# Performance work log

Hardware: AMD Instinct MI355X
Metric: run time of the kernel (lower is better)

Reference implementation:

```python
"""Hybrid bidirectional encoder trunk: DEPTH layers of a Hymba-style parallel-head-group block.

Per layer (pre-RMSNorm everywhere, plain residual adds):
  x = x + 1/2 * SwiGLU_1(RMSNorm(x))                       (macaron first half-step FFN)
  h = RMSNorm(x); [q|k|v|u] = h @ W_in                    (one combined input projection)
  a = windowed GQA(q,k,v) over |i-j|<=128 with per-head sink logit and shared T5 relative bias
  s = GLU(GELU(S5_fwd(u) + S5_bwd(u) + D*u))               (bidirectional complex-diagonal MIMO SSM)
  x = x + concat(RMSNorm(a), RMSNorm(s)) @ W_out          (one output projection)
  x = x + 1/2 * SwiGLU_2(RMSNorm(x))                       (macaron second half-step FFN)
Final RMSNorm.
Input x: (BATCH, SEQ, D_MODEL) float32. Output: (BATCH, SEQ, D_MODEL).
"""
import math
import jax, jax.numpy as jnp
from jax import lax

D_MODEL = 1024
BATCH = 8
SEQ = 4096
DEPTH = 4

D_MIX = D_MODEL
N_HEADS = 8
N_KV_HEADS = 2
HEAD_DIM = 64
D_ATTN = N_HEADS * HEAD_DIM
D_KV = N_KV_HEADS * HEAD_DIM
D_SSM = D_MIX - D_ATTN
SSM_GROUP = 16
N_SSM_GROUPS = D_SSM // SSM_GROUP
SSM_STATE = 64
N_DIR = 2
WINDOW = 128
BLOCK = 128
N_BUCKETS = 32
MAX_DISTANCE = 128
D_FF = 2816
D_IN = D_ATTN + 2 * D_KV + D_SSM
EPS = 1e-6
NEG_INF = -1e30


def rms_norm(x, g):
    xf = x.astype(jnp.float32)
    y = xf * lax.rsqrt(jnp.mean(xf * xf, axis=-1, keepdims=True) + EPS)
    return (y * g.astype(jnp.float32)).astype(x.dtype)


def swiglu(x, w_gate, w_up, w_down):
    return (jax.nn.silu(x @ w_gate) * (x @ w_up)) @ w_down


def t5_bucket(rel):
    """Bidirectional T5 bucket of rel = key_pos - query_pos (int32 array)."""
    half = N_BUCKETS // 2
    max_exact = half // 2
    ret = jnp.where(rel > 0, half, 0)
    n = jnp.abs(rel)
    nf = jnp.maximum(n, 1).astype(jnp.float32)
    large = max_exact + (jnp.log(nf / max_exact) / math.log(MAX_DISTANCE / max_exact)
                         * (half - max_exact)).astype(jnp.int32)
    large = jnp.minimum(large, half - 1)
    return ret + jnp.where(n < max_exact, n, large)


def banded_attention(q, k, v, sink, bias):
    """q: (B,L,H,Dh); k,v: (B,L,KV,Dh); sink: (H,); bias: (H,BLOCK,3*BLOCK). Returns (B,L,D_ATTN)."""
    b, l = q.shape[0], q.shape[1]
    nb = l // BLOCK
    grp = N_HEADS // N_KV_HEADS
    qb = q.reshape(b, nb, BLOCK, N_KV_HEADS, grp, HEAD_DIM)

    def windows(t):
        tb = t.reshape(b, nb, BLOCK, N_KV_HEADS, HEAD_DIM)
        pad = jnp.pad(tb, ((0, 0), (1, 1), (0, 0), (0, 0), (0, 0)))
        return jnp.concatenate([pad[:, :-2], pad[:, 1:-1], pad[:, 2:]], axis=2)

    kw, vw = windows(k), windows(v)
    s = jnp.einsum('bnqkgd,bnskd->bnkgqs', qb, kw).astype(jnp.float32) * (HEAD_DIM ** -0.5)
    s = s + bias.astype(jnp.float32).reshape(N_KV_HEADS, grp, BLOCK, 3 * BLOCK)
    qpos = jnp.arange(BLOCK)[:, None]
    kpos = jnp.arange(3 * BLOCK)[None, :] - BLOCK
    in_band = jnp.abs(kpos - qpos) <= WINDOW
    kabs = jnp.arange(nb)[:, None] * BLOCK + kpos
    k_valid = (kabs >= 0) & (kabs < l)
    mask = in_band[None] & k_valid[:, None, :]
    s = jnp.where(mask[None, :, None, None], s, NEG_INF)
    sink_b = sink.astype(jnp.float32).reshape(N_KV_HEADS, grp, 1, 1)
    m = jnp.maximum(jnp.max(s, axis=-1, keepdims=True), sink_b)
    p = jnp.exp(s - m)
    denom = jnp.sum(p, axis=-1, keepdims=True) + jnp.exp(sink_b - m)
    p = (p / denom).astype(v.dtype)
    o = jnp.einsum('bnkgqs,bnskd->bnqkgd', p, vw)
    return o.reshape(b, l, D_ATTN)


def _scan_combine(e1, e2):
    a1r, a1i, b1r, b1i = e1
    a2r, a2i, b2r, b2i = e2
    return (a2r * a1r - a2i * a1i,
            a2r * a1i + a2i * a1r,
            a2r * b1r - a2i * b1i + b2r,
            a2r * b1i + a2i * b1r + b2i)


def s5_direction(u, a_re, a_im, log_dt, b_re, b_im, c_re, c_im, reverse):
    """u: (B,L,G,H) f32; a: (G,P); log_dt: (G,); b: (G,P,H); c: (G,H,P). Returns Re(C state): (B,L,G,H)."""
    dt = jnp.exp(log_dt)[:, None]
    mag = jnp.exp(dt * a_re)
    ab_re = mag * jnp.cos(dt * a_im)
    ab_im = mag * jnp.sin(dt * a_im)
    den = a_re * a_re + a_im * a_im
    nr, ni = ab_re - 1.0, ab_im
    k_re = (nr * a_re + ni * a_im) / den
    k_im = (ni * a_re - nr * a_im) / den
    bb_re = k_re[..., None] * b_re - k_im[..., None] * b_im
    bb_im = k_re[..., None] * b_im + k_im[..., None] * b_re
    x_re = jnp.einsum('blgh,gph->blgp', u, bb_re)
    x_im = jnp.einsum('blgh,gph->blgp', u, bb_im)
    shape = x_re.shape
    elems = (jnp.broadcast_to(ab_re, shape), jnp.broadcast_to(ab_im, shape), x_re, x_im)
    _, _, s_re, s_im = lax.associative_scan(_scan_combine, elems, reverse=reverse, axis=1)
    return jnp.einsum('blgp,ghp->blgh', s_re, c_re) - jnp.einsum('blgp,ghp->blgh', s_im, c_im)


def s5_mixer(u, a_re, a_im, log_dt, b_re, b_im, c_re, c_im, d, w_glu, b_glu):
    """u: (B,L,D_SSM). Direction-stacked params have leading dim 2 (fwd, bwd). Returns (B,L,D_SSM)."""
    bsz, l = u.shape[0], u.shape[1]
    f32 = jnp.float32
    uf = u.astype(f32)
    ug = uf.reshape(bsz, l, N_SSM_GROUPS, SSM_GROUP)
    y = jnp.zeros_like(ug)
    for di, rev in ((0, False), (1, True)):
        y = y + s5_direction(ug, a_re[di].astype(f32), a_im[di].astype(f32), log_dt[di].astype(f32),
                             b_re[di].astype(f32), b_im[di].astype(f32),
                             c_re[di].astype(f32), c_im[di].astype(f32), rev)
    y = y.reshape(bsz, l, D_SSM) + d.astype(f32) * uf
    z = jax.nn.gelu(y)
    out = z * jax.nn.sigmoid(z @ w_glu.astype(f32) + b_glu.astype(f32))
    return out.astype(u.dtype)


def setup_inputs(seed: int = 0) -> dict:
    key = jax.random.key(seed)
    ks = iter(jax.random.split(key, 40))
    f32 = jnp.float32

    def nrm(shape, scale):
        return jax.random.normal(next(ks), shape, f32) * scale

    def gain(shape):
        return 1.0 + 0.02 * jax.random.normal(next(ks), shape, f32)

    L, D, G, P, H = DEPTH, D_MODEL, N_SSM_GROUPS, SSM_STATE, SSM_GROUP
    a_re_init = -0.5 * jnp.ones((L, N_DIR, G, P), f32)
    a_im_init = jnp.broadcast_to(jnp.pi * jnp.arange(P, dtype=f32), (L, N_DIR, G, P))
    return {
        "x": nrm((BATCH, SEQ, D), 1.0),
        "rel_bias_table": nrm((N_BUCKETS, N_HEADS), 0.5),
        "ffn1_norm": gain((L, D)),
        "ffn1_w_gate": nrm((L, D, D_FF), D ** -0.5),
        "ffn1_w_up": nrm((L, D, D_FF), D ** -0.5),
        "ffn1_w_down": nrm((L, D_FF, D), D_FF ** -0.5),
        "mix_norm": gain((L, D)),
        "w_in": nrm((L, D, D_IN), D ** -0.5),
        "attn_sink": nrm((L, N_HEADS), 0.5),
        "ssm_a_re": a_re_init - 0.02 * jnp.abs(jax.random.normal(next(ks), (L, N_DIR, G, P), f32)),
        "ssm_a_im": a_im_init + 0.01 * jax.random.normal(next(ks), (L, N_DIR, G, P), f32),
        "ssm_log_dt": jax.random.uniform(next(ks), (L, N_DIR, G), f32, math.log(1e-3), math.log(1e-1)),
        "ssm_b_re": nrm((L, N_DIR, G, P, H), (2.0 * H) ** -0.5),
        "ssm_b_im": nrm((L, N_DIR, G, P, H), (2.0 * H) ** -0.5),
        "ssm_c_re": nrm((L, N_DIR, G, H, P), (2.0 * P) ** -0.5),
        "ssm_c_im": nrm((L, N_DIR, G, H, P), (2.0 * P) ** -0.5),
        "ssm_d": nrm((L, D_SSM), 1.0),
        "ssm_w_glu": nrm((L, D_SSM, D_SSM), D_SSM ** -0.5),
        "ssm_b_glu": nrm((L, D_SSM), 0.01),
        "attn_out_norm": gain((L, D_ATTN)),
        "ssm_out_norm": gain((L, D_SSM)),
        "w_out": nrm((L, D_MIX, D), D_MIX ** -0.5),
        "ffn2_norm": gain((L, D)),
        "ffn2_w_gate": nrm((L, D, D_FF), D ** -0.5),
        "ffn2_w_up": nrm((L, D, D_FF), D ** -0.5),
        "ffn2_w_down": nrm((L, D_FF, D), D_FF ** -0.5),
        "final_norm": gain((D,)),
    }


def reference(x, rel_bias_table, ffn1_norm, ffn1_w_gate, ffn1_w_up, ffn1_w_down, mix_norm, w_in,
              attn_sink, ssm_a_re, ssm_a_im, ssm_log_dt, ssm_b_re, ssm_b_im, ssm_c_re, ssm_c_im,
              ssm_d, ssm_w_glu, ssm_b_glu, attn_out_norm, ssm_out_norm, w_out, ffn2_norm,
              ffn2_w_gate, ffn2_w_up, ffn2_w_down, final_norm):
    bsz, l = x.shape[0], x.shape[1]
    rel = (jnp.arange(3 * BLOCK)[None, :] - BLOCK) - jnp.arange(BLOCK)[:, None]
    bias = jnp.transpose(rel_bias_table[t5_bucket(rel)], (2, 0, 1))
    split_pts = [D_ATTN, D_ATTN + D_KV, D_ATTN + 2 * D_KV]
    for i in range(DEPTH):
        x = x + 0.5 * swiglu(rms_norm(x, ffn1_norm[i]), ffn1_w_gate[i], ffn1_w_up[i], ffn1_w_down[i])
        h = rms_norm(x, mix_norm[i])
        proj = h @ w_in[i]
        q, k, v, u = jnp.split(proj, split_pts, axis=-1)
        attn = banded_attention(q.reshape(bsz, l, N_HEADS, HEAD_DIM),
                                k.reshape(bsz, l, N_KV_HEADS, HEAD_DIM),
                                v.reshape(bsz, l, N_KV_HEADS, HEAD_DIM),
                                attn_sink[i], bias)
        ssm = s5_mixer(u, ssm_a_re[i], ssm_a_im[i], ssm_log_dt[i], ssm_b_re[i], ssm_b_im[i],
                       ssm_c_re[i], ssm_c_im[i], ssm_d[i], ssm_w_glu[i], ssm_b_glu[i])
        mixed = jnp.concatenate([rms_norm(attn, attn_out_norm[i]), rms_norm(ssm, ssm_out_norm[i])], axis=-1)
        x = x + mixed @ w_out[i]
        x = x + 0.5 * swiglu(rms_norm(x, ffn2_norm[i]), ffn2_w_gate[i], ffn2_w_up[i], ffn2_w_down[i])
    return rms_norm(x, final_norm)
```

## Files before the change

### kernel.hip

```cpp
#include <hip/hip_runtime.h>
#include <hip/hip_cooperative_groups.h>
#include <cstdio>
#include <cstdint>
namespace cg = cooperative_groups;
namespace pg8 {
#define PG8_LAS __attribute__((address_space(3)))
typedef unsigned short bf16_t;
typedef short bf16x8 __attribute__((ext_vector_type(8)));
typedef float f32x4 __attribute__((ext_vector_type(4)));
typedef unsigned u32x4 __attribute__((ext_vector_type(4)));
constexpr int BM = 256, BK = 64, HALF = 128, HTB = HALF * BK * 2  , STAGE_BYTES = 8 * HTB, NXCD = 8, WGM = 8;

__host__ __device__ __forceinline__ int lds_byte(int r, int c) { const int st = (r >> 4) * 2 + (c >> 5), rr = r & 15, cc = c & 31, ob = rr * 64 + cc * 2; return st * 1024 + (ob ^ (((ob >> 9) & 1) << 5)); }
__host__ __device__ __forceinline__ void stage_rc(int b, int& R, int& C) { const int st = b / 1024, sb = b % 1024, swz = sb ^ (((sb >> 9) & 1) << 5); R = (st >> 1) * 16 + swz / 64; C = (st & 1) * 32 + (swz % 64) / 2; }
__host__ __device__ __forceinline__ int perm32(int rho) { const int n = rho >> 4, i = rho & 15; return 8 * (i >> 2) + 4 * n + (i & 3); }

struct Unit { int pm, pn; };
struct Gemm { const bf16_t* A; const bf16_t* Bt; int M, N, K; };

struct StaticOrder {
    int nM, nN, nwg, G, c;
    __host__ __device__ void init(int M, int N, int G_, int c_) { nM = M / BM; nN = N / BM; nwg = nM * nN; G = G_; c = c_; }
    __host__ __device__ bool next(int i, Unit& u) const {
        const long L = (long)i * G + c; if (L >= nwg) return false;
        int wgid = (int)L; { const int q = nwg / NXCD, r = nwg % NXCD, xcd = wgid % NXCD, off = wgid / NXCD; wgid = (xcd < r ? xcd * (q + 1) : r * (q + 1) + (xcd - r) * q) + off; }
        const int nig = WGM * nN, gid = wgid / nig, fm = gid * WGM, gsz = (nM - fm) < WGM ? (nM - fm) : WGM;
        u.pm = fm + ((wgid % nig) % gsz); u.pn = (wgid % nig) / gsz; return true;
    }
    __device__ __forceinline__ void a_ready(const Unit&) const {}
    __device__ __forceinline__ void done(const Unit&) const {}
};

typedef float f32x2 __attribute__((ext_vector_type(2)));
typedef __bf16 bf16x2_t __attribute__((ext_vector_type(2)));
__device__ __forceinline__ unsigned cvt_pk_bf16(float lo, float hi) { const f32x2 v = {lo, hi}; return __builtin_bit_cast(unsigned, __builtin_convertvector(v, bf16x2_t)); }
typedef unsigned u32x2 __attribute__((ext_vector_type(2)));
constexpr float RMS_EPS = 1e-6f;
__device__ __forceinline__ float bf_lo(unsigned w) { return __uint_as_float(w << 16); }
__device__ __forceinline__ float bf_hi(unsigned w) { return __uint_as_float(w & 0xffff0000u); }
__device__ __forceinline__ float fast_sigmoid(float v) { return __builtin_amdgcn_rcpf(1.0f + __builtin_amdgcn_exp2f(-1.4426950408889634f * v)); }
__device__ __forceinline__ float row_rstd16(const float* ssq, int row, int fq) {
    const f32x4 v = *(const f32x4*)(ssq + ((size_t)fq * 32768 + row) * 4);
    float s = (v[0] + v[1]) + (v[2] + v[3]);
    s += __shfl_xor(s, 16); s += __shfl_xor(s, 32);
    return __builtin_amdgcn_rsqf(s * (1.0f / 1024.0f) + RMS_EPS);
}
__device__ __forceinline__ float row_rstd8(const float* ssq2, int row, int fq) {
    const f32x2 v = *(const f32x2*)(ssq2 + ((size_t)(fq & 1) * 32768 + row) * 4 + 2 * (fq >> 1));
    float s = v[0] + v[1];
    s += __shfl_xor(s, 16); s += __shfl_xor(s, 32);
    return __builtin_amdgcn_rsqf(s * (1.0f / 512.0f) + RMS_EPS);
}

struct EpiSwiGLU {
    static constexpr bool PERM = true, AFTER_DRAIN = false, MIDK = false;
    bf16_t* H; const float* ssq;
    __device__ __forceinline__ void operator()(const f32x4 (&acc)[2][2][4][2], const Unit& u, int wr, int wc, int fr, int fq) const {
        const int row0 = u.pm * BM + wr * 64 + fr, hc = u.pn * 128 + wc * 32 + 8 * fq;
        float rsv[8];
#pragma unroll
        for (int i = 0; i < 8; ++i) rsv[i] = row_rstd16(ssq, row0 + (i >> 2) * HALF + (i & 3) * 16, fq);
#pragma unroll
        for (int ai = 0; ai < 2; ++ai)
#pragma unroll
            for (int m = 0; m < 4; ++m) {
                const int row = row0 + ai * HALF + m * 16;
                const float rs = rsv[ai * 4 + m];
                float o[8];
#pragma unroll
                for (int n = 0; n < 2; ++n)
#pragma unroll
                    for (int j = 0; j < 4; ++j) { const float g = acc[ai][0][m][n][j] * rs, up = acc[ai][1][m][n][j] * rs; o[4 * n + j] = g * fast_sigmoid(g) * up; }
                u32x4 w; w.x = cvt_pk_bf16(o[0], o[1]); w.y = cvt_pk_bf16(o[2], o[3]); w.z = cvt_pk_bf16(o[4], o[5]); w.w = cvt_pk_bf16(o[6], o[7]);
                *(u32x4*)(H + (size_t)row * 2816 + hc) = w;
            }
    }
};

template <bool ROWSCALE> struct EpiResid {
    static constexpr bool PERM = true, AFTER_DRAIN = false, MIDK = false;
    bf16_t* xb; float* ssq; const float* ssq2; float scale;
    __device__ __forceinline__ void operator()(const f32x4 (&acc)[2][2][4][2], const Unit& u, int wr, int wc, int fr, int fq) const {
        const int row0 = u.pm * BM + wr * 64 + fr, col0 = u.pn * BM + wc * 32 + 8 * fq;
        float scv[8];
#pragma unroll
        for (int i = 0; i < 8; ++i) scv[i] = ROWSCALE ? row_rstd8(ssq2, row0 + (i >> 2) * HALF + (i & 3) * 16, fq) : scale;
#pragma unroll
        for (int ai = 0; ai < 2; ++ai) {
            u32x4 xv[4][2];
#pragma unroll
            for (int m = 0; m < 4; ++m)
#pragma unroll
                for (int bj = 0; bj < 2; ++bj) xv[m][bj] = *(const u32x4*)(xb + (size_t)(row0 + ai * HALF + m * 16) * 1024 + col0 + bj * HALF);
#pragma unroll
            for (int m = 0; m < 4; ++m) {
                const int row = row0 + ai * HALF + m * 16;
                const float sc = scv[ai * 4 + m];
                float ss = 0.f;
#pragma unroll
                for (int bj = 0; bj < 2; ++bj) {
                    const u32x4 xw = xv[m][bj]; const f32x4 a0 = acc[ai][bj][m][0] * sc, a1 = acc[ai][bj][m][1] * sc;
                    float o[8];
                    o[0] = bf_lo(xw.x) + a0[0]; o[1] = bf_hi(xw.x) + a0[1]; o[2] = bf_lo(xw.y) + a0[2]; o[3] = bf_hi(xw.y) + a0[3];
                    o[4] = bf_lo(xw.z) + a1[0]; o[5] = bf_hi(xw.z) + a1[1]; o[6] = bf_lo(xw.w) + a1[2]; o[7] = bf_hi(xw.w) + a1[3];
#pragma unroll
                    for (int j = 0; j < 8; ++j) ss += o[j] * o[j];
                    u32x4 w; w.x = cvt_pk_bf16(o[0], o[1]); w.y = cvt_pk_bf16(o[2], o[3]); w.z = cvt_pk_bf16(o[4], o[5]); w.w = cvt_pk_bf16(o[6], o[7]);
                    *(u32x4*)(xb + (size_t)row * 1024 + col0 + bj * HALF) = w;
                }
                ss += __shfl_xor(ss, 16); ss += __shfl_xor(ss, 32); if (fq == 0) ssq[((size_t)u.pn * 32768 + row) * 4 + wc] = ss;
            }
        }
    }
};

struct EpiProj {
    static constexpr bool PERM = true, AFTER_DRAIN = false, MIDK = false;
    bf16_t* proj; bf16_t* vT; const float* ssq;
    __device__ __forceinline__ void operator()(const f32x4 (&acc)[2][2][4][2], const Unit& u, int wr, int wc, int fr, int fq) const {
        const int row0 = u.pm * BM + wr * 64 + fr;
        float rsv[8];
#pragma unroll
        for (int i = 0; i < 8; ++i) rsv[i] = row_rstd16(ssq, row0 + (i >> 2) * HALF + (i & 3) * 16, fq);
#pragma unroll
        for (int ai = 0; ai < 2; ++ai)
#pragma unroll
            for (int m = 0; m < 4; ++m) {
                const int row = row0 + ai * HALF + m * 16;
                const float rs = rsv[ai * 4 + m];
#pragma unroll
                for (int bj = 0; bj < 2; ++bj) {
                    const f32x4 v0 = acc[ai][bj][m][0] * rs, v1 = acc[ai][bj][m][1] * rs;
                    u32x4 w; w.x = cvt_pk_bf16(v0[0], v0[1]); w.y = cvt_pk_bf16(v0[2], v0[3]); w.z = cvt_pk_bf16(v1[0], v1[1]); w.w = cvt_pk_bf16(v1[2], v1[3]);
                    if (u.pn == 2 && bj == 1) {
                        const int vc = wc * 32 + 8 * fq, b = row >> 12, t = row & 4095;
                        bf16_t* dst = vT + ((size_t)(b * 2 + (vc >> 6)) * 64 + (vc & 63)) * 4096 + t;
                        dst[0 * 4096] = (bf16_t)(w.x & 0xffffu); dst[1 * 4096] = (bf16_t)(w.x >> 16);
                        dst[2 * 4096] = (bf16_t)(w.y & 0xffffu); dst[3 * 4096] = (bf16_t)(w.y >> 16);
                        dst[4 * 4096] = (bf16_t)(w.z & 0xffffu); dst[5 * 4096] = (bf16_t)(w.z >> 16);
                        dst[6 * 4096] = (bf16_t)(w.w & 0xffffu); dst[7 * 4096] = (bf16_t)(w.w >> 16);
                    } else {
                        *(u32x4*)(proj + (size_t)row * 1280 + u.pn * BM + bj * HALF + wc * 32 + 8 * fq) = w;
                    }
                }
            }
    }
};

struct EpiGlu {
    static constexpr bool PERM = true, AFTER_DRAIN = false, MIDK = false;
    const bf16_t* z; bf16_t* s; const float* bglu; float* ssq2;
    __device__ __forceinline__ void operator()(const f32x4 (&acc)[2][2][4][2], const Unit& u, int wr, int wc, int fr, int fq) const {
        const int row0 = u.pm * BM + wr * 64 + fr;
#pragma unroll
        for (int ai = 0; ai < 2; ++ai)
// ... 273 lines not shown
        const float* x = INP(0); bf16* xb = (bf16*)(WSPTR() + WS_XB); float* ssq = (float*)(WSPTR() + WS_SSQ);
        for (int m = gw; m < NT; m += NGW) {
            const f32x4* xr = (const f32x4*)(x + (size_t)m * DM) + lane; u32x2* brow = (u32x2*)(xb + (size_t)m * DM) + lane;
            float s = 0.f;
#pragma unroll
            for (int j = 0; j < 4; ++j) { const f32x4 v = xr[64 * j]; u32x2 w; w.x = pk2(v[0], v[1]); w.y = pk2(v[2], v[3]); brow[64 * j] = w; s += (v[0] * v[0] + v[1] * v[1]) + (v[2] * v[2] + v[3] * v[3]); }
            s = wave_sum(s);
            if (lane < 16) ssq[((size_t)(lane >> 2) * NT + m) * 4 + (lane & 3)] = (lane == 0) ? s : 0.f;
        }
    }
    {
        f32x2* AB = (f32x2*)(WSPTR() + WS_ABAR); f32x2* AP = (f32x2*)(WSPTR() + WS_APOW); bf16* BB = (bf16*)(WSPTR() + WS_BB); bf16* CC = (bf16*)(WSPTR() + WS_CC);
        for (int cb = gw; cb < NLAYER * 2 * 32; cb += NGW) {
            const int p = lane;
            const float dt = __expf(INP(11)[cb]);
            const float are = INP(9)[cb * 64 + p], aim = INP(10)[cb * 64 + p];
            const float mag = __expf(dt * are); float sn, cs; sincos_rr(dt * aim, sn, cs);
            const float abr = mag * cs, abi = mag * sn;
            const float den = are * are + aim * aim, nr = abr - 1.0f, ni = abi;
            const float kr = (nr * are + ni * aim) / den, ki = (ni * are - nr * aim) / den;
            AB[cb * 64 + p] = (f32x2){abr, abi};
            float pr = abr, pi = abi;
#pragma unroll
            for (int q = 0; q < 9; ++q) { const float t0 = pr * pr - pi * pi, t1 = 2.0f * pr * pi; pr = t0; pi = t1; }
            AP[cb * 64 + p] = (f32x2){pr, pi};
            scr[2 * p] = kr; scr[2 * p + 1] = ki;
            LDS_FENCE();
            const float* bre = INP(12) + (size_t)cb * 64 * 16; const float* bim = INP(13) + (size_t)cb * 64 * 16;
            const float* cre = INP(14) + (size_t)cb * 16 * 64; const float* cim = INP(15) + (size_t)cb * 16 * 64;
#pragma unroll
            for (int tile = 0; tile < 4; ++tile) {
                const int pp = 32 * (tile & 1) + (lane & 31); const float kr2 = scr[2 * pp], ki2 = scr[2 * pp + 1];
                unsigned w[4];
#pragma unroll
                for (int j2 = 0; j2 < 4; ++j2) { float v[2];
#pragma unroll
                    for (int e = 0; e < 2; ++e) { const int h = 8 * (lane >> 5) + 2 * j2 + e; const float br = bre[pp * 16 + h], bi = bim[pp * 16 + h];
                        v[e] = (tile >> 1) ? (kr2 * bi + ki2 * br) : (kr2 * br - ki2 * bi); }
                    w[j2] = pk2(v[0], v[1]); }
                *(u32x4*)(BB + ((size_t)(cb * 4 + tile) * 64 + lane) * 8) = (u32x4){w[0], w[1], w[2], w[3]};
            }
#pragma unroll
            for (int kk = 0; kk < 4; ++kk) {
                unsigned w[4];
#pragma unroll
                for (int j2 = 0; j2 < 4; ++j2) { const int kap = 32 * kk + 8 * (lane >> 4) + 2 * j2, pp = kap >> 1, h = lane & 15;
                    w[j2] = pk2(cre[h * 64 + pp], -cim[h * 64 + pp]); }
                *(u32x4*)(CC + ((size_t)(cb * 4 + kk) * 64 + lane) * 8) = (u32x4){w[0], w[1], w[2], w[3]};
            }
            LDS_FENCE();
        }
    }
}

__device__ __forceinline__ void attn_phase(const Args& a, LAS unsigned char* lds, int layer, int G) {
    int tid_ = threadIdx.x; asm volatile("" : "+v"(tid_));
    const int tid = tid_, lane = tid & 63, h = __builtin_amdgcn_readfirstlane(tid >> 6), kvh = h >> 2;
    LAS float* biasT = (LAS float*)lds;
    LAS float* red = (LAS float*)(lds + 10240);
    const float* tab = INP(1);
    for (int e = tid; e < 8 * 320; e += NTHREADS) {
        const int hh = e / 320, ri = e % 320 - 32; float v = -1e30f;
        if (ri >= 0 && ri <= 256) { const int rel = ri - 128, n = rel < 0 ? -rel : rel; int bk = (rel > 0) ? 16 : 0;
            if (n < 8) bk += n; else { int lg = 2 + (31 - __builtin_clz((unsigned)(n * n))); bk += (lg < 15 ? lg : 15); }
            v = tab[bk * 8 + hh] * LOG2E; }
        biasT[e] = v;
    }
    __syncthreads();
    const bf16* proj = (const bf16*)(WSPTR() + WS_PROJ); const bf16* vT = (const bf16*)(WSPTR() + WS_VT); bf16* an = (bf16*)(WSPTR() + WS_MIX); const float* ssq2p = (const float*)(WSPTR() + WS_SSQ2);
    const float sinkv = INP(8)[layer * 8 + h] * LOG2E;
    const int ql = lane & 31, hi = lane >> 5;
    int par = 0;
    for (int ui = blockIdx.x; ui < 1024; ui += G, par ^= 1) {
        const int b = ui >> 7, q0 = (ui & 127) * 32, rowq = b * SEQ + q0;
        const bf16* qp = proj + (size_t)(rowq + ql) * DIN + h * 64 + 8 * hi;
        bf16x8 qf[4];
#pragma unroll
        for (int kk = 0; kk < 4; ++kk) qf[kk] = *(const bf16x8*)(qp + 16 * kk);
        float m = sinkv, lsum = 1.0f;
        f32x16 o0, o1;
#pragma unroll
        for (int r = 0; r < 16; ++r) { o0[r] = 0.f; o1[r] = 0.f; }
        const bf16* vbase = vT + ((size_t)(b * 2 + kvh) * 64 + ql) * SEQ + 4 * hi;
        for (int kt = 0; kt < 9; ++kt) {
            const int key0 = q0 - 128 + 32 * kt;
            if (key0 < 0 || key0 >= SEQ) continue;
            const bf16* kp = proj + (size_t)(b * SEQ + key0 + ql) * DIN + 512 + kvh * 64 + 8 * hi;
            bf16x8 kf[4];
#pragma unroll
            for (int kk = 0; kk < 4; ++kk) kf[kk] = *(const bf16x8*)(kp + 16 * kk);
            s16x4 vf[2][2][2];
#pragma unroll
            for (int dt = 0; dt < 2; ++dt)
#pragma unroll
                for (int s = 0; s < 2; ++s) { const bf16* vp = vbase + (size_t)(32 * dt) * SEQ + key0 + 16 * s; vf[dt][s][0] = *(const s16x4*)vp; vf[dt][s][1] = *(const s16x4*)(vp + 8); }
            f32x16 st;
#pragma unroll
            for (int r = 0; r < 16; ++r) st[r] = 0.f;
#pragma unroll
            for (int kk = 0; kk < 4; ++kk) st = __builtin_amdgcn_mfma_f32_32x32x16_bf16(kf[kk], qf[kk], st, 0, 0, 0);
            const LAS float* bt = biasT + h * 320 + 32 * kt + 32 - ql + 4 * hi;
            float tmax = -3.0e38f;
#pragma unroll
            for (int r = 0; r < 16; ++r) { st[r] += bt[(r & 3) + 8 * (r >> 2)]; tmax = fmaxf(tmax, st[r]); }
            tmax = fmaxf(tmax, __shfl_xor(tmax, 32));
            const float mnew = fmaxf(m, tmax), alpha = __builtin_amdgcn_exp2f(m - mnew); m = mnew;
            float ps = 0.f;
#pragma unroll
            for (int r = 0; r < 16; ++r) { st[r] = __builtin_amdgcn_exp2f(st[r] - mnew); ps += st[r]; }
            ps += __shfl_xor(ps, 32); lsum = lsum * alpha + ps;
#pragma unroll
            for (int r = 0; r < 16; ++r) { o0[r] *= alpha; o1[r] *= alpha; }
            bf16x8 pf[2];
#pragma unroll
            for (int s = 0; s < 2; ++s) { u32x4 w; w.x = pk2(st[8 * s + 0], st[8 * s + 1]); w.y = pk2(st[8 * s + 2], st[8 * s + 3]); w.z = pk2(st[8 * s + 4], st[8 * s + 5]); w.w = pk2(st[8 * s + 6], st[8 * s + 7]);
                pf[s] = __builtin_bit_cast(bf16x8, w); }
#pragma unroll
            for (int s = 0; s < 2; ++s) {
                bf16x8 v0 = __builtin_shufflevector(vf[0][s][0], vf[0][s][1], 0, 1, 2, 3, 4, 5, 6, 7);
                bf16x8 v1 = __builtin_shufflevector(vf[1][s][0], vf[1][s][1], 0, 1, 2, 3, 4, 5, 6, 7);
                o0 = __builtin_amdgcn_mfma_f32_32x32x16_bf16(v0, pf[s], o0, 0, 0, 0);
                o1 = __builtin_amdgcn_mfma_f32_32x32x16_bf16(v1, pf[s], o1, 0, 0, 0);
            }
        }
        const float inv = 1.0f / lsum;
        float ss = 0.f;
#pragma unroll
        for (int r = 0; r < 16; ++r) { o0[r] *= inv; o1[r] *= inv; ss += o0[r] * o0[r] + o1[r] * o1[r]; }
        ss += __shfl_xor(ss, 32);
        LAS float* rd = red + par * 256;
        if (hi == 0) rd[h * 32 + ql] = ss;
        __syncthreads();
        float tot = 0.f;
#pragma unroll
        for (int hh = 0; hh < 8; ++hh) tot += rd[hh * 32 + ql];
        const f32x4 sq = *(const f32x4*)(ssq2p + ((size_t)hi * NT + rowq + ql) * 4);
        float ts = (sq[0] + sq[1]) + (sq[2] + sq[3]); ts += __shfl_xor(ts, 32);
        const float rstd = __builtin_amdgcn_rsqf(tot * (1.0f / 512.0f) + 1e-6f) * __builtin_amdgcn_sqrtf(ts * (1.0f / 512.0f) + 1e-6f);
        bf16* op = an + (size_t)(rowq + ql) * 1024 + h * 64 + 4 * hi;
#pragma unroll
        for (int g4 = 0; g4 < 4; ++g4) {
            u32x2 w0, w1;
            w0.x = pk2(o0[4 * g4] * rstd, o0[4 * g4 + 1] * rstd); w0.y = pk2(o0[4 * g4 + 2] * rstd, o0[4 * g4 + 3] * rstd);
            w1.x = pk2(o1[4 * g4] * rstd, o1[4 * g4 + 1] * rstd); w1.y = pk2(o1[4 * g4 + 2] * rstd, o1[4 * g4 + 3] * rstd);
            *(u32x2*)(op + 8 * g4) = w0; *(u32x2*)(op + 32 + 8 * g4) = w1;
        }
    }
}

constexpr int XS_STRIDE = 68;
template <bool BWD, int MODE  >
__device__ __forceinline__ void ssm_pass(const bf16* proj, int rowbase, int g, const bf16x8* BBp, const bf16x8* CCp, float ar, float ai, float& sr, float& si,
                                         LAS unsigned* XS, int lane, f32x4* ysc, const float* Dp, bf16* zbuf) {
    bf16x8 bb[4], cc[4];
#pragma unroll
    for (int t = 0; t < 4; ++t) { bb[t] = BBp[t * 64 + lane]; if (MODE > 0) cc[t] = CCp[t * 64 + lane]; }
    const int ql = lane & 31, hi = lane >> 5;
    const bf16* up = proj + (size_t)(rowbase + ql) * DIN + 768 + g * 16 + 8 * hi;
    bf16x8 ucur = *(const bf16x8*)(up + (size_t)(BWD ? 15 : 0) * 32 * DIN);
    float dval = 0.f; if (MODE == 2) dval = Dp[g * 16 + (lane & 15)];
    for (int c = 0; c < 16; ++c) {
        const int ch = BWD ? 15 - c : c;
        bf16x8 unext = ucur;
        if (c < 15) unext = *(const bf16x8*)(up + (size_t)(BWD ? ch - 1 : ch + 1) * 32 * DIN);
        f32x16 z16;
#pragma unroll
        for (int r = 0; r < 16; ++r) z16[r] = 0.f;
        const f32x16 x0 = __builtin_amdgcn_mfma_f32_32x32x16_bf16(ucur, bb[0], z16, 0, 0, 0);
        const f32x16 x1 = __builtin_amdgcn_mfma_f32_32x32x16_bf16(ucur, bb[1], z16, 0, 0, 0);
        const f32x16 x2 = __builtin_amdgcn_mfma_f32_32x32x16_bf16(ucur, bb[2], z16, 0, 0, 0);
        const f32x16 x3 = __builtin_amdgcn_mfma_f32_32x32x16_bf16(ucur, bb[3], z16, 0, 0, 0);
#pragma unroll
        for (int r = 0; r < 16; ++r) { const int t = crow(r, hi); XS[t * XS_STRIDE + ql] = pk2(x0[r], x2[r]); XS[t * XS_STRIDE + 32 + ql] = pk2(x1[r], x3[r]); }
        LDS_FENCE();
#pragma unroll
        for (int tt = 0; tt < 32; ++tt) {
            const int t = BWD ? 31 - tt : tt;
            const unsigned v = XS[t * XS_STRIDE + lane];
            const float nr = fmaf(ar, sr, fmaf(-ai, si, bflo(v))), ni = fmaf(ar, si, fmaf(ai, sr, bfhi(v)));
            sr = nr; si = ni;
            if (MODE > 0) XS[t * XS_STRIDE + lane] = pk2(sr, si);
        }
        if (MODE > 0) {
            LDS_FENCE();
            f32x4 y0 = (f32x4){0.f, 0.f, 0.f, 0.f}, y1 = y0;
            if (MODE == 2) { y0 = ysc[(ch * 2 + 0) * 64 + lane]; y1 = ysc[(ch * 2 + 1) * 64 + lane]; }
            const LAS unsigned char* ab = (const LAS unsigned char*)XS + (lane & 15) * (XS_STRIDE * 4) + (lane >> 4) * 16;
#pragma unroll
            for (int kk = 0; kk < 4; ++kk) {
                const bf16x8 a0 = *(const LAS bf16x8*)(ab + kk * 64), a1 = *(const LAS bf16x8*)(ab + 16 * XS_STRIDE * 4 + kk * 64);
                y0 = __builtin_amdgcn_mfma_f32_16x16x32_bf16(a0, cc[kk], y0, 0, 0, 0);
                y1 = __builtin_amdgcn_mfma_f32_16x16x32_bf16(a1, cc[kk], y1, 0, 0, 0);
            }
            if (MODE == 1) { ysc[(ch * 2 + 0) * 64 + lane] = y0; ysc[(ch * 2 + 1) * 64 + lane] = y1; }
            else {
                const int hcol = g * 16 + (lane & 15);
#pragma unroll
                for (int rt = 0; rt < 2; ++rt)
#pragma unroll
                    for (int i = 0; i < 4; ++i) {
                        const int row = rowbase + 32 * ch + 16 * rt + 4 * (lane >> 4) + i;
                        const float uv = bf2f(proj[(size_t)row * DIN + 768 + hcol]);
                        const float y = (rt ? y1[i] : y0[i]) + dval * uv;
                        const float zz = y * __builtin_amdgcn_rcpf(1.0f + __builtin_amdgcn_exp2f(-2.3022082f * (y + 0.044715f * y * y * y)));
                        zbuf[(size_t)row * 512 + hcol] = (bf16)f2bf(zz);
                    }
            }
            LDS_FENCE();
        }
        ucur = unext;
    }
}

__device__ __forceinline__ void ssm_p1(const Args& a, LAS unsigned char* lds, int layer, int G) {
    int tid_ = threadIdx.x; asm volatile("" : "+v"(tid_));
    const int tid = tid_, lane = tid & 63, wave = __builtin_amdgcn_readfirstlane(tid >> 6);
    LAS unsigned* XS = (LAS unsigned*)(lds + 16384 + wave * (32 * XS_STRIDE * 4));
    const bf16* proj = (const bf16*)(WSPTR() + WS_PROJ);
    const f32x2* AB = (const f32x2*)(WSPTR() + WS_ABAR); f32x2* SE = (f32x2*)(WSPTR() + WS_SEGE);
    const int gw = blockIdx.x * NWAVES + wave, NGW = G * NWAVES;
    for (int wt = gw; wt < 4096; wt += NGW) {
        const int dir = wt & 1, seg = (wt >> 1) & 7, g = (wt >> 4) & 31, b = wt >> 9;
        const int cb = (layer * 2 + dir) * 32 + g;
        const f32x2 ab = AB[cb * 64 + lane];
        float sr = 0.f, si = 0.f;
        const bf16x8* BBp = (const bf16x8*)(WSPTR() + WS_BB) + (size_t)cb * 4 * 64;
        const int rowbase = b * SEQ + seg * 512;
        if (dir) ssm_pass<true, 0>(proj, rowbase, g, BBp, nullptr, ab[0], ab[1], sr, si, XS, lane, nullptr, nullptr, nullptr);
        else     ssm_pass<false, 0>(proj, rowbase, g, BBp, nullptr, ab[0], ab[1], sr, si, XS, lane, nullptr, nullptr, nullptr);
        SE[((size_t)((b * 32 + g) * 2 + dir) * 8 + seg) * 64 + lane] = (f32x2){sr, si};
    }
}
__device__ __forceinline__ void ssm_p3(const Args& a, LAS unsigned char* lds, int layer, int G) {
    int tid_ = threadIdx.x; asm volatile("" : "+v"(tid_));
    const int tid = tid_, lane = tid & 63, wave = __builtin_amdgcn_readfirstlane(tid >> 6);
    LAS unsigned* XS = (LAS unsigned*)(lds + 16384 + wave * (32 * XS_STRIDE * 4));
    const bf16* proj = (const bf16*)(WSPTR() + WS_PROJ); bf16* zbuf = (bf16*)(WSPTR() + WS_Z);
    const f32x2* AB = (const f32x2*)(WSPTR() + WS_ABAR); const f32x2* AP = (const f32x2*)(WSPTR() + WS_APOW); const f32x2* SE = (const f32x2*)(WSPTR() + WS_SEGE);
    const int gw = blockIdx.x * NWAVES + wave, NGW = G * NWAVES;
    (void)gw; (void)NGW;
    for (int wg = blockIdx.x; wg < 256; wg += G) {
        const int wt = wg * 8 + wave, g = (wg & 3) * 8 + wave, seg = (wg >> 2) & 7, b = wg >> 5;
        const int rowbase = b * SEQ + seg * 512;
        f32x4* ysc = (f32x4*)(WSPTR() + WS_YSCR) + (size_t)wt * (16 * 2 * 64);
        {
            const int cb = (layer * 2 + 1) * 32 + g;
            const f32x2 ab = AB[cb * 64 + lane], ap = AP[cb * 64 + lane];
            const f32x2* se = SE + ((size_t)((b * 32 + g) * 2 + 1) * 8) * 64 + lane;
            float sr = 0.f, si = 0.f;
            for (int k = 7; k > seg && !DIAG_NOCARRY; --k) { const f32x2 e = se[k * 64]; const float nr = ap[0] * sr - ap[1] * si + e[0], ni = ap[0] * si + ap[1] * sr + e[1]; sr = nr; si = ni; }
            ssm_pass<true, 1>(proj, rowbase, g, (const bf16x8*)(WSPTR() + WS_BB) + (size_t)cb * 256, (const bf16x8*)(WSPTR() + WS_CC) + (size_t)cb * 256, ab[0], ab[1], sr, si, XS, lane, ysc, nullptr, nullptr);
        }
        {
            const int cb = (layer * 2 + 0) * 32 + g;
            const f32x2 ab = AB[cb * 64 + lane], ap = AP[cb * 64 + lane];
            const f32x2* se = SE + ((size_t)((b * 32 + g) * 2 + 0) * 8) * 64 + lane;
            float sr = 0.f, si = 0.f;
            for (int k = 0; k < seg && !DIAG_NOCARRY; ++k) { const f32x2 e = se[k * 64]; const float nr = ap[0] * sr - ap[1] * si + e[0], ni = ap[0] * si + ap[1] * sr + e[1]; sr = nr; si = ni; }
            ssm_pass<false, 2>(proj, rowbase, g, (const bf16x8*)(WSPTR() + WS_BB) + (size_t)cb * 256, (const bf16x8*)(WSPTR() + WS_CC) + (size_t)cb * 256, ab[0], ab[1], sr, si, XS, lane, ysc, INP(16) + layer * 512, zbuf);
        }
    }
}

__device__ __forceinline__ void final_norm(const Args& a, int G) {
    int tid_ = threadIdx.x; asm volatile("" : "+v"(tid_));
    const int tid = tid_, lane = tid & 63, wave = __builtin_amdgcn_readfirstlane(tid >> 6);
    const int gw = blockIdx.x * NWAVES + wave, NGW = G * NWAVES;
    const float* ssq = (const float*)(WSPTR() + WS_SSQ); const bf16* xb = (const bf16*)(WSPTR() + WS_XB); float* out = OUTPTR();
    const f32x4* gn = (const f32x4*)INP(26) + 2 * lane;
    f32x4 gv[2][2];
#pragma unroll
    for (int j = 0; j < 2; ++j) { gv[j][0] = gn[128 * j]; gv[j][1] = gn[128 * j + 1]; }
    for (int m = gw; m < NT; m += NGW) {
        float s = (lane < 16) ? ssq[((size_t)(lane >> 2) * NT + m) * 4 + (lane & 3)] : 0.f; s = wave_sum(s);
        const float rs = __builtin_amdgcn_rsqf(s * (1.0f / 1024.0f) + 1e-6f);
        const u32x4* xr = (const u32x4*)(xb + (size_t)m * DM) + lane; f32x4* orow = (f32x4*)(out + (size_t)m * DM) + 2 * lane;
#pragma unroll
        for (int j = 0; j < 2; ++j) { const u32x4 w = xr[64 * j];
            orow[128 * j] = (f32x4){bflo(w.x), bfhi(w.x), bflo(w.y), bfhi(w.y)} * rs * gv[j][0];
            orow[128 * j + 1] = (f32x4){bflo(w.z), bfhi(w.z), bflo(w.w), bfhi(w.w)} * rs * gv[j][1]; }
    }
}

#define XB_TMO      128
#define XB_XCNT(j)  (256  + 64 * (j))
// ... 167 lines not shown
```

Measured before the change: 6.508 ms.

## Double-buffer attention K/V loads, skip rescale, vectorize SwiGLU epilogue, prefetch SSM inputs

The banded attention loop now computes valid key-tile bounds up front and double-buffers K/V register loads, so the next tile's global loads overlap the current tile's MFMA and softmax work. The bias is folded into the MFMA accumulator init, and the running-max rescale is skipped when no lane's max increases. The SwiGLU epilogue is rewritten with packed float2 math using exp2/rcp and a folded rstd scale. The SSM MODE 2 path issues its ysc and u-value loads before the recurrence, hiding their latency. These changes raise register pressure and add branching in the attention loop.

```diff
diff --git a/kernel.hip b/kernel.hip
--- a/kernel.hip
+++ b/kernel.hip
@@ -65,12 +65,18 @@
 #pragma unroll
             for (int m = 0; m < 4; ++m) {
                 const int row = row0 + ai * HALF + m * 16;
-                const float rs = rsv[ai * 4 + m];
+                const float rs = rsv[ai * 4 + m], c1 = -1.4426950408889634f * rs, c2 = rs * rs;
                 float o[8];
 #pragma unroll
                 for (int n = 0; n < 2; ++n)
 #pragma unroll
-                    for (int j = 0; j < 4; ++j) { const float g = acc[ai][0][m][n][j] * rs, up = acc[ai][1][m][n][j] * rs; o[4 * n + j] = g * fast_sigmoid(g) * up; }
+                    for (int jp = 0; jp < 2; ++jp) {
+                        const f32x2 ag = {acc[ai][0][m][n][2 * jp], acc[ai][0][m][n][2 * jp + 1]}, au = {acc[ai][1][m][n][2 * jp], acc[ai][1][m][n][2 * jp + 1]};
+                        const f32x2 e = ag * c1; f32x2 t; t.x = __builtin_amdgcn_exp2f(e.x); t.y = __builtin_amdgcn_exp2f(e.y);
+                        const f32x2 dd = t + 1.0f; f32x2 r; r.x = __builtin_amdgcn_rcpf(dd.x); r.y = __builtin_amdgcn_rcpf(dd.y);
+                        const f32x2 p = (ag * au) * (r * c2);
+                        o[4 * n + 2 * jp] = p.x; o[4 * n + 2 * jp + 1] = p.y;
+                    }
                 u32x4 w; w.x = cvt_pk_bf16(o[0], o[1]); w.y = cvt_pk_bf16(o[2], o[3]); w.z = cvt_pk_bf16(o[4], o[5]); w.w = cvt_pk_bf16(o[6], o[7]);
                 *(u32x4*)(H + (size_t)row * 2816 + hc) = w;
             }
@@ -510,47 +516,46 @@
 #pragma unroll
         for (int r = 0; r < 16; ++r) { o0[r] = 0.f; o1[r] = 0.f; }
         const bf16* vbase = vT + ((size_t)(b * 2 + kvh) * 64 + ql) * SEQ + 4 * hi;
-        for (int kt = 0; kt < 9; ++kt) {
-            const int key0 = q0 - 128 + 32 * kt;
-            if (key0 < 0 || key0 >= SEQ) continue;
-            const bf16* kp = proj + (size_t)(b * SEQ + key0 + ql) * DIN + 512 + kvh * 64 + 8 * hi;
-            bf16x8 kf[4];
-#pragma unroll
-            for (int kk = 0; kk < 4; ++kk) kf[kk] = *(const bf16x8*)(kp + 16 * kk);
-            s16x4 vf[2][2][2];
-#pragma unroll
-            for (int dt = 0; dt < 2; ++dt)
-#pragma unroll
-                for (int s = 0; s < 2; ++s) { const bf16* vp = vbase + (size_t)(32 * dt) * SEQ + key0 + 16 * s; vf[dt][s][0] = *(const s16x4*)vp; vf[dt][s][1] = *(const s16x4*)(vp + 8); }
-            f32x16 st;
-#pragma unroll
-            for (int r = 0; r < 16; ++r) st[r] = 0.f;
-#pragma unroll
-            for (int kk = 0; kk < 4; ++kk) st = __builtin_amdgcn_mfma_f32_32x32x16_bf16(kf[kk], qf[kk], st, 0, 0, 0);
-            const LAS float* bt = biasT + h * 320 + 32 * kt + 32 - ql + 4 * hi;
-            float tmax = -3.0e38f;
-#pragma unroll
-            for (int r = 0; r < 16; ++r) { st[r] += bt[(r & 3) + 8 * (r >> 2)]; tmax = fmaxf(tmax, st[r]); }
-            tmax = fmaxf(tmax, __shfl_xor(tmax, 32));
-            const float mnew = fmaxf(m, tmax), alpha = __builtin_amdgcn_exp2f(m - mnew); m = mnew;
-            float ps = 0.f;
-#pragma unroll
-            for (int r = 0; r < 16; ++r) { st[r] = __builtin_amdgcn_exp2f(st[r] - mnew); ps += st[r]; }
-            ps += __shfl_xor(ps, 32); lsum = lsum * alpha + ps;
-#pragma unroll
-            for (int r = 0; r < 16; ++r) { o0[r] *= alpha; o1[r] *= alpha; }
-            bf16x8 pf[2];
-#pragma unroll
-            for (int s = 0; s < 2; ++s) { u32x4 w; w.x = pk2(st[8 * s + 0], st[8 * s + 1]); w.y = pk2(st[8 * s + 2], st[8 * s + 3]); w.z = pk2(st[8 * s + 4], st[8 * s + 5]); w.w = pk2(st[8 * s + 6], st[8 * s + 7]);
-                pf[s] = __builtin_bit_cast(bf16x8, w); }
-#pragma unroll
-            for (int s = 0; s < 2; ++s) {
-                bf16x8 v0 = __builtin_shufflevector(vf[0][s][0], vf[0][s][1], 0, 1, 2, 3, 4, 5, 6, 7);
-                bf16x8 v1 = __builtin_shufflevector(vf[1][s][0], vf[1][s][1], 0, 1, 2, 3, 4, 5, 6, 7);
-                o0 = __builtin_amdgcn_mfma_f32_32x32x16_bf16(v0, pf[s], o0, 0, 0, 0);
-                o1 = __builtin_amdgcn_mfma_f32_32x32x16_bf16(v1, pf[s], o1, 0, 0, 0);
-            }
-        }
+        const bf16* kbase = proj + (size_t)(b * SEQ + ql) * DIN + 512 + kvh * 64 + 8 * hi;
+        const int rb = ui & 127, kt_lo = (4 - rb) > 0 ? (4 - rb) : 0, kt_hi = (132 - rb) < 9 ? (132 - rb) : 9;
+        bf16x8 kf[4]; s16x4 vf[2][2][2];
+#define ATT_LOAD(KF, VF, kt_) do { const int key0_ = q0 - 128 + 32 * (kt_); const bf16* kp_ = kbase + (size_t)key0_ * DIN; \
+            _Pragma("unroll") for (int kk = 0; kk < 4; ++kk) KF[kk] = *(const bf16x8*)(kp_ + 16 * kk); \
+            _Pragma("unroll") for (int dt = 0; dt < 2; ++dt) _Pragma("unroll") for (int s = 0; s < 2; ++s) { const bf16* vp_ = vbase + (size_t)(32 * dt) * SEQ + key0_ + 16 * s; VF[dt][s][0] = *(const s16x4*)vp_; VF[dt][s][1] = *(const s16x4*)(vp_ + 8); } } while (0)
+        bf16x8 kg[4]; s16x4 vg[2][2][2];
+#define ATT_TILE(KF, VF, kt_) do { \
+            const LAS float* bt = biasT + h * 320 + 32 * (kt_) + 32 - ql + 4 * hi; \
+            f32x16 st; \
+            _Pragma("unroll") for (int r = 0; r < 16; ++r) st[r] = bt[(r & 3) + 8 * (r >> 2)]; \
+            _Pragma("unroll") for (int kk = 0; kk < 4; ++kk) st = __builtin_amdgcn_mfma_f32_32x32x16_bf16(KF[kk], qf[kk], st, 0, 0, 0); \
+            float tmax = st[0]; \
+            _Pragma("unroll") for (int r = 1; r < 16; ++r) tmax = fmaxf(tmax, st[r]); \
+            tmax = fmaxf(tmax, __shfl_xor(tmax, 32)); \
+            if (__builtin_amdgcn_ballot_w64(tmax > m) != 0ull) { \
+                const float mnew = fmaxf(m, tmax), alpha = __builtin_amdgcn_exp2f(m - mnew); m = mnew; lsum *= alpha; \
+                _Pragma("unroll") for (int r = 0; r < 16; ++r) { o0[r] *= alpha; o1[r] *= alpha; } } \
+            float ps = 0.f; \
+            _Pragma("unroll") for (int r = 0; r < 16; ++r) { st[r] = __builtin_amdgcn_exp2f(st[r] - m); ps += st[r]; } \
+            ps += __shfl_xor(ps, 32); lsum += ps; \
+            bf16x8 pf[2]; \
+            _Pragma("unroll") for (int s = 0; s < 2; ++s) { u32x4 w; w.x = pk2(st[8 * s + 0], st[8 * s + 1]); w.y = pk2(st[8 * s + 2], st[8 * s + 3]); w.z = pk2(st[8 * s + 4], st[8 * s + 5]); w.w = pk2(st[8 * s + 6], st[8 * s + 7]); \
+                pf[s] = __builtin_bit_cast(bf16x8, w); } \
+            _Pragma("unroll") for (int s = 0; s < 2; ++s) { \
+                const bf16x8 v0 = __builtin_shufflevector(VF[0][s][0], VF[0][s][1], 0, 1, 2, 3, 4, 5, 6, 7); \
+                const bf16x8 v1 = __builtin_shufflevector(VF[1][s][0], VF[1][s][1], 0, 1, 2, 3, 4, 5, 6, 7); \
+                o0 = __builtin_amdgcn_mfma_f32_32x32x16_bf16(v0, pf[s], o0, 0, 0, 0); \
+                o1 = __builtin_amdgcn_mfma_f32_32x32x16_bf16(v1, pf[s], o1, 0, 0, 0); } } while (0)
+        ATT_LOAD(kf, vf, kt_lo);
+        for (int kt = kt_lo; kt < kt_hi; kt += 2) {
+            { const int ktn = (kt + 1 < kt_hi) ? kt + 1 : kt; ATT_LOAD(kg, vg, ktn); }
+            ATT_TILE(kf, vf, kt);
+            if (kt + 1 < kt_hi) {
+                { const int ktn = (kt + 2 < kt_hi) ? kt + 2 : kt + 1; ATT_LOAD(kf, vf, ktn); }
+                ATT_TILE(kg, vg, kt + 1);
+            }
+        }
+#undef ATT_TILE
+#undef ATT_LOAD
         const float inv = 1.0f / lsum;
         float ss = 0.f;
 #pragma unroll
@@ -591,6 +596,12 @@
         const int ch = BWD ? 15 - c : c;
         bf16x8 unext = ucur;
         if (c < 15) unext = *(const bf16x8*)(up + (size_t)(BWD ? ch - 1 : ch + 1) * 32 * DIN);
+        f32x4 y0 = (f32x4){0.f, 0.f, 0.f, 0.f}, y1 = y0; bf16 uvl[8];
+        if (MODE == 2) {
+            y0 = ysc[(ch * 2 + 0) * 64 + lane]; y1 = ysc[(ch * 2 + 1) * 64 + lane];
+#pragma unroll
+            for (int q = 0; q < 8; ++q) uvl[q] = proj[(size_t)(rowbase + 32 * ch + 16 * (q >> 2) + 4 * (lane >> 4) + (q & 3)) * DIN + 768 + g * 16 + (lane & 15)];
+        }
         f32x16 z16;
 #pragma unroll
         for (int r = 0; r < 16; ++r) z16[r] = 0.f;
@@ -611,8 +622,6 @@
         }
         if (MODE > 0) {
             LDS_FENCE();
-            f32x4 y0 = (f32x4){0.f, 0.f, 0.f, 0.f}, y1 = y0;
-            if (MODE == 2) { y0 = ysc[(ch * 2 + 0) * 64 + lane]; y1 = ysc[(ch * 2 + 1) * 64 + lane]; }
             const LAS unsigned char* ab = (const LAS unsigned char*)XS + (lane & 15) * (XS_STRIDE * 4) + (lane >> 4) * 16;
 #pragma unroll
             for (int kk = 0; kk < 4; ++kk) {
@@ -628,7 +637,7 @@
 #pragma unroll
                     for (int i = 0; i < 4; ++i) {
                         const int row = rowbase + 32 * ch + 16 * rt + 4 * (lane >> 4) + i;
-                        const float uv = bf2f(proj[(size_t)row * DIN + 768 + hcol]);
+                        const float uv = bf2f(uvl[rt * 4 + i]);
                         const float y = (rt ? y1[i] : y0[i]) + dval * uv;
                         const float zz = y * __builtin_amdgcn_rcpf(1.0f + __builtin_amdgcn_exp2f(-2.3022082f * (y + 0.044715f * y * y * y)));
                         zbuf[(size_t)row * 512 + hcol] = (bf16)f2bf(zz);
```

After: 6.401 ms. Within noise of the previous version (-1.6%).
